# Performance work log

Hardware: AMD Instinct MI355X
Metric: run time of the kernel (lower is better)

## Reference

```python
import math
import jax
import jax.numpy as jnp
from jax import lax

D_MODEL = 2048
BATCH = 2
SEQ = 16384
DEPTH = 2

GRID_W = 64
CTX_LEN = 256
ROPE_THETA = 10000.0
Q_BLOCK = 128
NORM_EPS = 1e-6
NEG_INF = -1e30

N_BRANCHES = 4
BRANCH_WIDTH = D_MODEL // 4
MLSTM_HEADS = 4
MLSTM_DV = BRANCH_WIDTH // MLSTM_HEADS
MLSTM_DK = MLSTM_DV // 2
MLSTM_CHUNK = 128
DIFF_HEADS = 4
DIFF_D = BRANCH_WIDTH // (2 * DIFF_HEADS)
SWA_HEADS = 8
SWA_KV_HEADS = 2
SWA_D = BRANCH_WIDTH // SWA_HEADS
SWA_WINDOW = 128
GQA_HEADS = 4
GQA_KV_HEADS = 2
GQA_D = BRANCH_WIDTH // GQA_HEADS
FFN_HIDDEN = -(-8 * D_MODEL // (3 * 256)) * 256

IN_SPLITS = (
    MLSTM_HEADS * MLSTM_DK,
    MLSTM_HEADS * MLSTM_DK,
    MLSTM_HEADS * MLSTM_DV,
    MLSTM_HEADS * MLSTM_DV,
    4 * MLSTM_HEADS,
    DIFF_HEADS * 2 * DIFF_D,
    DIFF_HEADS * 2 * DIFF_D,
    DIFF_HEADS * 2 * DIFF_D,
    SWA_HEADS * SWA_D,
    SWA_KV_HEADS * SWA_D,
    SWA_KV_HEADS * SWA_D,
    GQA_HEADS * GQA_D,
    GQA_KV_HEADS * GQA_D,
    GQA_KV_HEADS * GQA_D,
    N_BRANCHES * D_MODEL,
)
D_IN = sum(IN_SPLITS)


def rms_norm(x, g):
    xf = x.astype(jnp.float32)
    y = xf * lax.rsqrt(jnp.mean(xf * xf, axis=-1, keepdims=True) + NORM_EPS)
    return (y * g.astype(jnp.float32)).astype(x.dtype)


def modulate(h, shift, scale):
    return h * (1 + scale) + shift


def split_cols(p):
    offsets = []
    acc = 0
    for s in IN_SPLITS[:-1]:
        acc += s
        offsets.append(acc)
    return jnp.split(p, offsets, axis=-1)


def axial_rope_tables(rows, head_dim):
    row = jnp.repeat(jnp.arange(rows, dtype=jnp.float32), GRID_W)
    col = jnp.tile(jnp.arange(GRID_W, dtype=jnp.float32), rows)
    n_freq = head_dim // 4
    inv = ROPE_THETA ** (-jnp.arange(n_freq, dtype=jnp.float32) / n_freq)
    ang = jnp.stack([row[:, None] * inv, col[:, None] * inv], axis=1)
    return jnp.cos(ang), jnp.sin(ang)


def apply_rope(x, cos, sin):
    b, n, h, d = x.shape
    xr = x.reshape(b, n, h, 2, 2, d // 4)
    x1, x2 = xr[..., 0, :], xr[..., 1, :]
    c = cos[None, :, None].astype(x.dtype)
    s = sin[None, :, None].astype(x.dtype)
    return jnp.stack([x1 * c - x2 * s, x2 * c + x1 * s], axis=-2).reshape(b, n, h, d)


def dense_gqa(q, k, v, sink=None):
    b, nq, hq, d = q.shape
    hkv, dv = k.shape[2], v.shape[-1]
    g = hq // hkv
    nb = nq // Q_BLOCK
    qb = q.reshape(b, nb, Q_BLOCK, hkv, g, d).transpose(1, 0, 2, 3, 4, 5)
    scale = d ** -0.5

    def block(qblk):
        s = jnp.einsum("bqhgd,bkhd->bhgqk", qblk, k).astype(jnp.float32) * scale
        if sink is not None:
            sk = jnp.broadcast_to(sink.astype(jnp.float32).reshape(1, hkv, g, 1, 1), s.shape[:-1] + (1,))
            p = jax.nn.softmax(jnp.concatenate([s, sk], axis=-1), axis=-1)[..., :-1]
        else:
            p = jax.nn.softmax(s, axis=-1)
        return jnp.einsum("bhgqk,bkhd->bqhgd", p.astype(v.dtype), v)

    o = lax.map(block, qb)
    return o.transpose(1, 0, 2, 3, 4, 5).reshape(b, nq, hq, dv)


def window_attention(q, k, v, k_ctx, v_ctx, sink):
    b, n, hq, d = q.shape
    hkv = k.shape[2]
    g = hq // hkv
    nb = n // Q_BLOCK
    nc = k_ctx.shape[1]
    span = Q_BLOCK + 2 * SWA_WINDOW
    pad = ((0, 0), (SWA_WINDOW, SWA_WINDOW), (0, 0), (0, 0))
    k_pad = jnp.pad(k, pad)
    v_pad = jnp.pad(v, pad)
    qb = q.reshape(b, nb, Q_BLOCK, hkv, g, d).transpose(1, 0, 2, 3, 4, 5)
    scale = d ** -0.5
    sink_l = sink.astype(jnp.float32).reshape(1, hkv, g, 1, 1)

    def block(args):
        j, qblk = args
        start = j * Q_BLOCK
        kb = lax.dynamic_slice_in_dim(k_pad, start, span, axis=1)
        vb = lax.dynamic_slice_in_dim(v_pad, start, span, axis=1)
        qpos = start + jnp.arange(Q_BLOCK)
        kpos = start - SWA_WINDOW + jnp.arange(span)
        valid = (jnp.abs(qpos[:, None] - kpos[None, :]) <= SWA_WINDOW) & (kpos[None, :] >= 0) & (kpos[None, :] < n)
        s_band = jnp.einsum("bqhgd,bkhd->bhgqk", qblk, kb).astype(jnp.float32) * scale
        s_band = jnp.where(valid, s_band, NEG_INF)
        s_ctx = jnp.einsum("bqhgd,bkhd->bhgqk", qblk, k_ctx).astype(jnp.float32) * scale
        s_sink = jnp.broadcast_to(sink_l, s_ctx.shape[:-1] + (1,))
        p = jax.nn.softmax(jnp.concatenate([s_ctx, s_band, s_sink], axis=-1), axis=-1).astype(v.dtype)
        return (jnp.einsum("bhgqk,bkhd->bqhgd", p[..., :nc], v_ctx)
                + jnp.einsum("bhgqk,bkhd->bqhgd", p[..., nc:nc + span], vb))

    o = lax.map(block, (jnp.arange(nb), qb))
    return o.transpose(1, 0, 2, 3, 4, 5).reshape(b, n, hq, v.shape[-1])


def diff_attention(q, k, v, lam):
    b, nq, h, _, d = q.shape
    nb = nq // Q_BLOCK
    qb = q.reshape(b, nb, Q_BLOCK, h, 2, d).transpose(1, 0, 2, 3, 4, 5)
    scale = d ** -0.5
    lam_f = lam.astype(jnp.float32)[None, :, None, None]

    def block(qblk):
        s = jnp.einsum("bqhmd,bkhmd->bhmqk", qblk, k).astype(jnp.float32) * scale
        p = jax.nn.softmax(s, axis=-1)
        a = p[:, :, 0] - lam_f * p[:, :, 1]
        return jnp.einsum("bhqk,bkhe->bqhe", a.astype(v.dtype), v)

    o = lax.map(block, qb)
    return o.transpose(1, 0, 2, 3, 4).reshape(b, nq, h, v.shape[-1])


def mlstm_chunked(q, k, v, ig, lf, state):
    b, n, h, dk = q.shape
    dv = v.shape[-1]
    L = MLSTM_CHUNK
    nc = n // L

    def to_chunks(a):
        a = a.astype(jnp.float32).reshape((b, nc, L, h) + a.shape[3:])
        return jnp.moveaxis(a, 2, 3).swapaxes(0, 1)

    xs = (to_chunks(q), to_chunks(k) * (dk ** -0.5), to_chunks(v), to_chunks(ig), to_chunks(lf))
    tril = jnp.tril(jnp.ones((L, L), dtype=bool))

    def step(carry, inp):
        C, nv, m = carry
        qc, kc, vc, ic, fc = inp
        bcum = jnp.cumsum(fc, axis=-1)
        dmat = bcum[..., :, None] - bcum[..., None, :] + ic[..., None, :]
        dmat = jnp.where(tril, dmat, NEG_INF)
        inter = bcum + m[..., None]
        m_t = jnp.maximum(inter, jnp.max(dmat, axis=-1))
        w_intra = jnp.exp(dmat - m_t[..., None])
        w_inter = jnp.exp(inter - m_t)
        s = jnp.einsum("bhtd,bhsd->bhts", qc, kc) * w_intra
        num = (w_inter[..., None] * jnp.einsum("bhvd,bhtd->bhtv", C, qc)
               + jnp.einsum("bhts,bhsv->bhtv", s, vc))
        den = w_inter * jnp.einsum("bhd,bhtd->bht", nv, qc) + jnp.sum(s, axis=-1)
        hout = num / jnp.maximum(jnp.abs(den), jnp.exp(-m_t))[..., None]
        b_last = bcum[..., -1]
        log_w = b_last[..., None] - bcum + ic
        m_new = jnp.maximum(b_last + m, jnp.max(log_w, axis=-1))
        decay = jnp.exp(b_last + m - m_new)
        w_s = jnp.exp(log_w - m_new[..., None])
        C_new = decay[..., None, None] * C + jnp.einsum("bhs,bhsv,bhsd->bhvd", w_s, vc, kc)
        n_new = decay[..., None] * nv + jnp.einsum("bhs,bhsd->bhd", w_s, kc)
        return (C_new, n_new, m_new), hout

    state, hs = lax.scan(step, state, xs)
    hs = jnp.moveaxis(hs.swapaxes(0, 1), 2, 3).reshape(b, n, h, dv)
    return hs.astype(v.dtype), state


def mlstm_mixer(pc, pl, gate_b, norm_g, ctx_out):
    def prep(p):
        q, k, v, o, gt = p
        b, n = q.shape[:2]
        q = q.reshape(b, n, MLSTM_HEADS, MLSTM_DK)
        k = k.reshape(b, n, MLSTM_HEADS, MLSTM_DK)
        v = v.reshape(b, n, MLSTM_HEADS, MLSTM_DV)
        gt = gt.astype(jnp.float32).reshape(b, n, 4, MLSTM_HEADS) + gate_b.astype(jnp.float32)
        fwd = (q, k, v, gt[:, :, 0], jax.nn.log_sigmoid(gt[:, :, 1]))
        bwd = tuple(jnp.flip(a, axis=1) for a in (q, k, v, gt[:, :, 2], jax.nn.log_sigmoid(gt[:, :, 3])))
        return fwd, bwd, o

    fc, bc, oc = prep(pc)
    fl, bl, ol = prep(pl)
    b = ol.shape[0]
    zero = (jnp.zeros((b, MLSTM_HEADS, MLSTM_DV, MLSTM_DK), jnp.float32),
            jnp.zeros((b, MLSTM_HEADS, MLSTM_DK), jnp.float32),
            jnp.zeros((b, MLSTM_HEADS), jnp.float32))
    hc_f, st_f = mlstm_chunked(*fc, zero)
    hl_f, _ = mlstm_chunked(*fl, st_f)
    hc_b, st_b = mlstm_chunked(*bc, zero)
    hl_b, _ = mlstm_chunked(*bl, st_b)
    g = norm_g.reshape(MLSTM_HEADS, MLSTM_DV)

    def finish(h, o):
        bb, n = h.shape[:2]
        h = rms_norm(h, g).reshape(bb, n, MLSTM_HEADS * MLSTM_DV)
        return h * jax.nn.sigmoid(o)

    yl = finish(hl_f + jnp.flip(hl_b, axis=1), ol)
    yc = finish(hc_f + jnp.flip(hc_b, axis=1), oc) if ctx_out else None
    return yc, yl


def diff_mixer(pc, pl, lam_params, norm_g, lam_init, rope, ctx_out):
    def heads(p):
        q, k, v = p
        b, n = q.shape[:2]
        return (q.reshape(b, n, 2 * DIFF_HEADS, DIFF_D),
                k.reshape(b, n, 2 * DIFF_HEADS, DIFF_D),
                v.reshape(b, n, DIFF_HEADS, 2 * DIFF_D))

    qc, kc, vc = heads(pc)
    ql, kl, vl = heads(pl)
    ql = apply_rope(ql, *rope)
    kl = apply_rope(kl, *rope)

    def pair(a):
        return a.reshape(a.shape[0], a.shape[1], DIFF_HEADS, 2, DIFF_D)

    lp = lam_params.astype(jnp.float32)
    lam = jnp.exp(jnp.sum(lp[0] * lp[1], axis=-1)) - jnp.exp(jnp.sum(lp[2] * lp[3], axis=-1)) + lam_init
    g = norm_g.reshape(DIFF_HEADS, 2 * DIFF_D)

    def finish(o):
        b, n = o.shape[:2]
        return (rms_norm(o, g) * (1.0 - lam_init)).reshape(b, n, DIFF_HEADS * 2 * DIFF_D)

    k_all = jnp.concatenate([pair(kc), pair(kl)], axis=1)
    v_all = jnp.concatenate([vc, vl], axis=1)
    yl = finish(diff_attention(pair(ql), k_all, v_all, lam))
    yc = finish(diff_attention(pair(qc), pair(kc), vc, lam)) if ctx_out else None
    return yc, yl


def swa_mixer(pc, pl, sink, rope, ctx_out):
    def heads(p):
        q, k, v = p
        b, n = q.shape[:2]
        return (q.reshape(b, n, SWA_HEADS, SWA_D),
                k.reshape(b, n, SWA_KV_HEADS, SWA_D),
                v.reshape(b, n, SWA_KV_HEADS, SWA_D))

    qc, kc, vc = heads(pc)
    ql, kl, vl = heads(pl)
# ... rest of the reference not shown
```

## Files before the change

kernel.hip:

```cpp
#include <hip/hip_runtime.h>
#include <hip/hip_bf16.h>
#include <hip/hip_cooperative_groups.h>
#include <cstdio>
#include <cstdint>
namespace cg = cooperative_groups;

constexpr int DM = 2048, NBATCH = 2, SEQ = 16384, CTX = 256, DEPTH = 2;
constexpr int TPB = SEQ + CTX;
constexpr int MROWS = NBATCH * TPB;
constexpr int DIN = 13072, NMIX = 4880, PP = 5120;
constexpr int FF = 5632;
constexpr int C_MQ = 0, C_MK = 256, C_MV = 512, C_MO = 1024, C_MG = 1536, C_DQ = 1552, C_DK = 2064, C_DV = 2576, C_SQ = 3088, C_SK = 3600, C_SV = 3728,
              C_GQ = 3856, C_GK = 4368, C_GV = 4624;
constexpr int NCHUNK = TPB / 128;
constexpr float NORM_EPS = 1e-6f;

constexpr size_t MiB = 1u << 20;
constexpr size_t WS_MODP = 0;
constexpr size_t WS_MOD = 5 * MiB;
constexpr size_t WS_ROPE = 5 * MiB + 512 * 1024;
constexpr size_t WS_LAM = 5 * MiB + 768 * 1024;
constexpr size_t WS_MSC = 6 * MiB;
constexpr size_t WS_NST = 6 * MiB + 512 * 1024;
constexpr size_t WS_W = 8 * MiB;
// ... 649 lines not shown
__device__ __forceinline__ void s1_phase(const Frame& F, CArgsP0 a, int l) {
    if (l == 0) {
        const float* modp = (const float*)(F.ws + WS_MODP); float* mod = (float*)(F.ws + WS_MOD); const float* adab = a->in[5];
        for (int idx = blockIdx.x * 512 + F.tid; idx < 2 * 3 * 12288; idx += F.G * 512) {
            const int l2 = idx / (3 * 12288), rem = idx - l2 * 3 * 12288, w = rem / 12288, j = rem - w * 12288;
            float s = adab[l2 * 12288 + j];
#pragma unroll
            for (int ks = 0; ks < 16; ++ks) s += modp[(size_t)((l2 * 16 + ks) * 3 + w) * 12288 + j];
            mod[idx] = s;
        }
    }
    float* scr = (float*)F.lds + F.wave * (64 * 33);
    const float* w_in = a->in[7] + (size_t)l * DM * DIN; const float* w_br = a->in[15] + (size_t)l * 4 * 512 * DM; const float* w_out = a->in[16] + (size_t)l * DM * DM;
    const float* w_up = a->in[18] + (size_t)l * DM * 2 * FF; const float* w_dn = a->in[19] + (size_t)l * FF * DM;
    constexpr int I_IN = 32 * (PP / 32), I_G = 32 * (8192 / 32), I_B = 4 * 8 * 64, I_O = 32 * 64, I_U = 32 * (2 * FF / 32), I_D = (FF / 64) * 64;
    constexpr int NITEMS = I_IN + I_G + I_B + I_O + I_U + I_D;
    for (int it = F.gw; it < NITEMS; it += F.NGW) {
        int r = it;
        if (r < I_IN) { const int nblk = PP / 32; transpose_item<1>(w_in, DIN, DM, (bf16raw*)(F.ws + WS_WIN), r / nblk, r % nblk, scr, F.lane); continue; } r -= I_IN;
        if (r < I_G) { const int nblk = 8192 / 32; transpose_item<2>(w_in, DIN, DM, (bf16raw*)(F.ws + WS_WG), r / nblk, r % nblk, scr, F.lane); continue; } r -= I_G;
        if (r < I_B) { const int i = r / 512, rr = r % 512; transpose_item<0>(w_br + (size_t)i * 512 * DM, DM, 512, (bf16raw*)(F.ws + WS_WB) + (size_t)i * DM * 512, rr / 64, rr % 64, scr, F.lane); continue; } r -= I_B;
        if (r < I_O) { transpose_item<0>(w_out, DM, DM, (bf16raw*)(F.ws + WS_WOUT), r / 64, r % 64, scr, F.lane); continue; } r -= I_O;
        if (r < I_U) { const int nblk = 2 * FF / 32; transpose_item<3>(w_up, 2 * FF, DM, (bf16raw*)(F.ws + WS_WUP), r / nblk, r % nblk, scr, F.lane); continue; } r -= I_U;
        transpose_item<0>(w_dn, DM, FF, (bf16raw*)(F.ws + WS_WDN), r / 64, r % 64, scr, F.lane);
    }
}

__device__ __forceinline__ void norm_mod_phase(const Frame& F, const XPtr xin, const float* __restrict__ gam, const float* __restrict__ modl, int shi, int sci, bf16raw* __restrict__ out) {
    constexpr int RPW = 17;
    int curw = -1; f32x4_t ca[8], cb[8];
    const int rbeg = F.gw * RPW, rend = (rbeg + RPW < MROWS) ? rbeg + RPW : MROWS;
    for (int r = rbeg; r < rend; ++r) {
        const int b = r / TPB, t = r - b * TPB, w = (t < CTX) ? 2 : b;
        if (w != curw) { curw = w;
#pragma unroll
            for (int j = 0; j < 8; ++j) { const int col = 4 * F.lane + 256 * j; const f32x4_t g = *(const f32x4_t*)(gam + col), sc = *(const f32x4_t*)(modl + (size_t)w * 12288 + sci * 2048 + col);
                ca[j] = g * (sc + 1.0f); cb[j] = *(const f32x4_t*)(modl + (size_t)w * 12288 + shi * 2048 + col); } }
        const f32x4_t* xr = (const f32x4_t*)xin.row(r) + F.lane;
        f32x4_t v[8]; float s = 0.f;
#pragma unroll
        for (int j = 0; j < 8; ++j) { v[j] = xr[64 * j]; s += (v[j].x * v[j].x + v[j].y * v[j].y) + (v[j].z * v[j].z + v[j].w * v[j].w); }
        const float rstd = 1.0f / sqrtf(wave_sum(s) * (1.f / DM) + NORM_EPS);
        u32x2_t* o8 = (u32x2_t*)(out + (size_t)r * DM) + F.lane;
#pragma unroll
        for (int j = 0; j < 8; ++j) { const f32x4_t y = v[j] * rstd * ca[j] + cb[j]; u32x2_t w2; w2.x = pk2(y.x, y.y); w2.y = pk2(y.z, y.w); o8[64 * j] = w2; }
    }
}
__device__ __forceinline__ void final_norm_phase(const Frame& F, float* x, const float* __restrict__ gam) {
    for (int r = F.gw; r < NBATCH * SEQ; r += F.NGW) {
        f32x4_t* xr = (f32x4_t*)(x + (size_t)r * DM) + F.lane; f32x4_t v[8]; float s = 0.f;
#pragma unroll
        for (int j = 0; j < 8; ++j) { v[j] = xr[64 * j]; s += (v[j].x * v[j].x + v[j].y * v[j].y) + (v[j].z * v[j].z + v[j].w * v[j].w); }
        const float rstd = 1.0f / sqrtf(wave_sum(s) * (1.f / DM) + NORM_EPS);
#pragma unroll
        for (int j = 0; j < 8; ++j) xr[64 * j] = v[j] * rstd * *(const f32x4_t*)(gam + 4 * F.lane + 256 * j);
    }
}

__device__ __forceinline__ void rope_phase(const Frame& F, bf16raw* P, const float* __restrict__ qg, const float* __restrict__ kg) {
    const float* tab = (const float*)(F.ws + WS_ROPE);
    for (int r = F.gw; r < MROWS; r += F.NGW) {
        const int b = r / TPB, t = r - b * TPB; const bool latent = t >= CTX; const int pos = t - CTX, prow = pos >> 6, pcol = pos & 63;
        bf16raw* Pr = P + (size_t)r * PP;
#pragma unroll
        for (int pass = 0; pass < 3; ++pass) {
            const int vp = pass * 64 + F.lane; const bool act = vp < 152;
            int x1c = 0, x2c = 0, f0 = 0, axis = 0, hcol = 0; bool d128 = false; const float* gn = qg;
            if (vp < 48) { d128 = true; const int v2 = (vp < 32) ? vp : vp - 32; const int head = v2 >> 3, i = v2 & 7; axis = i >> 2; const int j = i & 3; f0 = 8 * j;
                const int base = ((vp < 32) ? C_GQ : C_GK) + head * 128 + axis * 64; x1c = base + 8 * j; x2c = x1c + 32; hcol = axis * 64 + 8 * j; gn = (vp < 32) ? qg : kg; }
            else if (act) { const int v3 = vp - 48, seg = v3 >> 5, w = v3 & 31, head = w >> 2, i = w & 3; axis = i >> 1; const int j = i & 1; f0 = 8 * j;
                const int sb = (seg == 0) ? C_DQ : (seg == 1) ? C_DK : (seg == 2) ? C_SQ : C_SK; const int base = sb + head * 64 + axis * 32; x1c = base + 8 * j; x2c = x1c + 16; }
            float x1[8], x2[8]; float ss = 0.f;
            if (act && (d128 || latent)) { unpack8(*(const u32x4_t*)(Pr + x1c), x1); unpack8(*(const u32x4_t*)(Pr + x2c), x2); }
            else {
#pragma unroll
                for (int e = 0; e < 8; ++e) { x1[e] = 0.f; x2[e] = 0.f; } }
            if (pass == 0) {
#pragma unroll
                for (int e = 0; e < 8; ++e) ss += x1[e] * x1[e] + x2[e] * x2[e];
                ss += __shfl_xor(ss, 1); ss += __shfl_xor(ss, 2); ss += __shfl_xor(ss, 4);
                if (d128) { const float rstd = 1.0f / sqrtf(ss * (1.f / 128.f) + NORM_EPS);
#pragma unroll
                    for (int e = 0; e < 8; ++e) { x1[e] = x1[e] * rstd * gn[hcol + e]; x2[e] = x2[e] * rstd * gn[hcol + 32 + e]; } }
            }
            if (act && latent) {
                const int p = axis ? pcol : prow;
                const float* ct = d128 ? tab + 8192 + p * 32 + f0 : tab + p * 16 + f0; const float* st = d128 ? tab + 16384 + p * 32 + f0 : tab + 4096 + p * 16 + f0;
#pragma unroll
                for (int e = 0; e < 8; ++e) { const float cc = ct[e], sn = st[e], a1 = x1[e], a2 = x2[e]; x1[e] = a1 * cc - a2 * sn; x2[e] = a2 * cc + a1 * sn; }
            }
            if (act && (d128 || latent)) { *(u32x4_t*)(Pr + x1c) = pack8(x1); *(u32x4_t*)(Pr + x2c) = pack8(x2); }
        }
    }
}

__device__ __forceinline__ int tbmap(int dir, int j) { return dir == 0 ? j : (j == 0 ? 1 : (j == 1 ? 0 : 131 - j)); }
__device__ __forceinline__ float log_sigmoid_f(float x) { return fminf(x, 0.f) - log1pf(expf(-fabsf(x))); }
__device__ __forceinline__ void gate_scan(const bf16raw* __restrict__ P, const float* __restrict__ gb, int r0, int head, int dir, int lane, float (&ig)[2], float (&bc)[2], float& blast) {
    float lf[2];
#pragma unroll
    for (int k = 0; k < 2; ++k) { const int s = 2 * lane + k, tok = dir ? 127 - s : s; const bf16raw* pr = P + (size_t)(r0 + tok) * PP + C_MG;
        ig[k] = bf1(pr[(2 * dir) * 4 + head]) + gb[(2 * dir) * 4 + head]; lf[k] = log_sigmoid_f(bf1(pr[(2 * dir + 1) * 4 + head]) + gb[(2 * dir + 1) * 4 + head]); }
    const float c1 = lf[0] + lf[1]; float v = c1;
#pragma unroll
    for (int o = 1; o < 64; o <<= 1) { const float tt = __shfl_up(v, o); if (lane >= o) v += tt; }
    const float excl = v - c1; bc[0] = excl + lf[0]; bc[1] = excl + c1; blast = __shfl(v, 63);
}
__device__ __forceinline__ void mlstm_a_phase(const Frame& F, const bf16raw* __restrict__ P, const float* __restrict__ gb) {
    float* ks = (float*)F.lds;
    float* vs = ks + 128 * 64;
    float* wts = vs + 128 * 128;
    float* CST = (float*)(F.ws + WS_CST); float* NST = (float*)(F.ws + WS_NST); float* MSC = (float*)(F.ws + WS_MSC);
    for (int u = blockIdx.x; u < 16 * NCHUNK; u += F.G) {
        const int chain = u / NCHUNK, tb = u - chain * NCHUNK, bb = chain >> 3, head = (chain >> 1) & 3, dir = chain & 1;
        const int r0 = bb * TPB + tb * 128;
        __syncthreads();
        if (F.wave == 0) {
            float ig[2], bc[2], bl; gate_scan(P, gb, r0, head, dir, F.lane, ig, bc, bl);
            const float lw0 = bl - bc[0] + ig[0], lw1 = bl - bc[1] + ig[1]; const float ml = wave_max(fmaxf(lw0, lw1));
            const int s0 = 2 * F.lane; wts[dir ? 127 - s0 : s0] = expf(lw0 - ml); wts[dir ? 126 - s0 : s0 + 1] = expf(lw1 - ml);
            if (F.lane == 0) { MSC[chain * NCHUNK + tb] = bl; MSC[16 * NCHUNK + chain * NCHUNK + tb] = ml; }
        }
        __syncthreads();
#pragma unroll
        for (int i = 0; i < 2; ++i) { const int vi = F.tid + 512 * i, tok = vi >> 3, c8 = (vi & 7) * 8; float f[8]; unpack8(*(const u32x4_t*)(P + (size_t)(r0 + tok) * PP + C_MK + head * 64 + c8), f);
            const float w = wts[tok] * 0.125f;
#pragma unroll
            for (int e = 0; e < 8; ++e) ks[tok * 64 + c8 + e] = f[e] * w; }
#pragma unroll
        for (int i = 0; i < 4; ++i) { const int vi = F.tid + 512 * i, tok = vi >> 4, c8 = (vi & 15) * 8; float f[8]; unpack8(*(const u32x4_t*)(P + (size_t)(r0 + tok) * PP + C_MV + head * 128 + c8), f);
#pragma unroll
            for (int e = 0; e < 8; ++e) vs[tok * 128 + c8 + e] = f[e]; }
        __syncthreads();
        const int vg = F.tid & 31, dg = F.tid >> 5;
        f32x4_t acc[4];
#pragma unroll
        for (int i = 0; i < 4; ++i) acc[i] = (f32x4_t){0.f, 0.f, 0.f, 0.f};
#pragma unroll 4
        for (int tok = 0; tok < 128; ++tok) { const f32x4_t vv = *(const f32x4_t*)(vs + tok * 128 + 4 * vg), kv = *(const f32x4_t*)(ks + tok * 64 + 4 * dg);
            acc[0] += kv * vv.x; acc[1] += kv * vv.y; acc[2] += kv * vv.z; acc[3] += kv * vv.w; }
        float* Co = CST + (size_t)(chain * NCHUNK + tb) * 8192;
#pragma unroll
        for (int i = 0; i < 4; ++i) *(f32x4_t*)(Co + (4 * vg + i) * 64 + 4 * dg) = acc[i];
        if (F.tid < 64) { float s = 0.f;
#pragma unroll 8
            for (int tok = 0; tok < 128; ++tok) s += ks[tok * 64 + F.tid];
            NST[(size_t)(chain * NCHUNK + tb) * 64 + F.tid] = s; }
    }
}
__device__ __forceinline__ void mlstm_b_phase(const Frame& F) {
    float* CST = (float*)(F.ws + WS_CST); float* NST = (float*)(F.ws + WS_NST); float* MSC = (float*)(F.ws + WS_MSC);
    const float* BL = MSC; const float* ML = MSC + 16 * NCHUNK; float* MS = MSC + 32 * NCHUNK;
    for (int e = blockIdx.x * 512 + F.tid; e < 16 * 8192; e += F.G * 512) {
        const int chain = e >> 13, idx = e & 8191, dir = chain & 1; const bool hn = idx < 64;
        float C = 0.f, nv = 0.f, m = 0.f;
        for (int j0 = 0; j0 < NCHUNK; j0 += 10) {
            float cl[10], nl[10], bl[10], ml[10];
#pragma unroll
            for (int i = 0; i < 10; ++i) { const int tb = tbmap(dir, j0 + i), ci = chain * NCHUNK + tb; cl[i] = CST[(size_t)ci * 8192 + idx]; nl[i] = hn ? NST[(size_t)ci * 64 + idx] : 0.f; bl[i] = BL[ci]; ml[i] = ML[ci]; }
#pragma unroll
            for (int i = 0; i < 10; ++i) { const int tb = tbmap(dir, j0 + i), ci = chain * NCHUNK + tb;
                CST[(size_t)ci * 8192 + idx] = C; if (hn) NST[(size_t)ci * 64 + idx] = nv; if (idx == 0) MS[ci] = m;
                const float mnew = fmaxf(bl[i] + m, ml[i]); const float dec = expf(bl[i] + m - mnew), wg = expf(ml[i] - mnew);
                C = dec * C + wg * cl[i]; nv = dec * nv + wg * nl[i]; m = mnew; }
        }
    }
}
__device__ __forceinline__ void mlstm_c_unit(const Frame& F, const bf16raw* __restrict__ P, const float* __restrict__ gb, const float* __restrict__ ng, bf16raw* __restrict__ Y, int bb, int head, int tb) {
    constexpr int KP = 72, SP = 132;
    bf16raw* qs = (bf16raw*)F.lds;
    bf16raw* kc = qs + 128 * 64;
    bf16raw* vs = kc + 128 * KP;
    float* Ss = (float*)(vs + 128 * 128);
    float* sm = Ss + 128 * SP;
    float* a_tok = sm, *M_tok = sm + 128, *bc_tok = sm + 256, *nst = sm + 384, *misc = sm + 448;
    const float* CST = (const float*)(F.ws + WS_CST); const float* NST = (const float*)(F.ws + WS_NST); const float* MS = (const float*)(F.ws + WS_MSC) + 32 * NCHUNK;
    const int r0 = bb * TPB + tb * 128;
    int tidl = F.tid; asm volatile("" : "+v"(tidl));
    const int vg = tidl & 15, tg = tidl >> 4;
    float hsum[4][8];
#pragma unroll
    for (int a = 0; a < 4; ++a)
#pragma unroll
        for (int e = 0; e < 8; ++e) hsum[a][e] = 0.f;
    for (int dir = 0; dir < 2; ++dir) {
        const int chain = bb * 8 + head * 2 + dir, ci = chain * NCHUNK + tb;
        __syncthreads();
        int tA = F.tid; asm volatile("" : "+v"(tA));
#pragma unroll
        for (int i = 0; i < 2; ++i) { const int vi = tA + 512 * i, tok = vi >> 3, c8 = (vi & 7) * 8; const bf16raw* pr = P + (size_t)(r0 + tok) * PP + head * 64 + c8;
            *(u32x4_t*)(qs + tok * 64 + c8) = *(const u32x4_t*)(pr + C_MQ); *(u32x4_t*)(kc + tok * KP + c8) = *(const u32x4_t*)(pr + C_MK); }
#pragma unroll
        for (int i = 0; i < 4; ++i) { const int vi = tA + 512 * i, tok = vi >> 4, c8 = (vi & 15) * 8; *(u32x4_t*)(vs + tok * 128 + c8) = *(const u32x4_t*)(P + (size_t)(r0 + tok) * PP + C_MV + head * 128 + c8); }
        const float m_prev = MS[ci];
        if (F.wave == 0) {
            float ig[2], bc[2], bl; gate_scan(P, gb, r0, head, dir, F.lane, ig, bc, bl);
            const float a0 = ig[0] - bc[0], a1 = ig[1] - bc[1];
            const float pm = fmaxf(a0, a1); float v = pm;
#pragma unroll
            for (int o = 1; o < 64; o <<= 1) { const float tt = __shfl_up(v, o); if (F.lane >= o) v = fmaxf(v, tt); }
            float ex = __shfl_up(v, 1); if (F.lane == 0) ex = -3.0e38f;
            const float M0 = fmaxf(m_prev, fmaxf(ex, a0)), M1 = fmaxf(m_prev, fmaxf(ex, pm));
            const int s0 = 2 * F.lane, t0 = dir ? 127 - s0 : s0, t1 = dir ? 126 - s0 : s0 + 1;
            a_tok[t0] = a0; a_tok[t1] = a1; M_tok[t0] = M0; M_tok[t1] = M1; bc_tok[t0] = bc[0]; bc_tok[t1] = bc[1];
        } else if (F.wave == 1) { nst[F.lane] = NST[(size_t)ci * 64 + F.lane]; }
        __syncthreads();
        {
            float sacc[4][8];
#pragma unroll
            for (int a = 0; a < 4; ++a)
#pragma unroll
                for (int i = 0; i < 8; ++i) sacc[a][i] = 0.f;
#pragma unroll 1
            for (int d0 = 0; d0 < 64; d0 += 8) {
                float qf[4][8];
#pragma unroll
                for (int a = 0; a < 4; ++a) unpack8(*(const u32x4_t*)(qs + (4 * tg + a) * 64 + d0), qf[a]);
#pragma unroll
                for (int i = 0; i < 8; ++i) { float kf[8]; unpack8(*(const u32x4_t*)(kc + (vg + 16 * i) * KP + d0), kf);
#pragma unroll
                    for (int a = 0; a < 4; ++a)
#pragma unroll
                        for (int e = 0; e < 8; ++e) sacc[a][i] += qf[a][e] * kf[e]; }
            }
#pragma unroll
            for (int a = 0; a < 4; ++a) { const int t = 4 * tg + a; const float Mt = M_tok[t];
#pragma unroll
                for (int i = 0; i < 8; ++i) { const int s = vg + 16 * i; const bool ok = dir ? (s >= t) : (s <= t);
                    Ss[t * SP + s] = ok ? sacc[a][i] * 0.125f * expf(a_tok[s] - Mt) : 0.f; } }
        }
        __syncthreads();
        {
            const float* Cg = CST + (size_t)ci * 8192;
#pragma unroll
            for (int i = 0; i < 4; ++i) { const int vi = tA + 512 * i, vrow = vi >> 4, c4 = (vi & 15) * 4; const f32x4_t cv = *(const f32x4_t*)(Cg + vrow * 64 + c4);
                u32x2_t w; w.x = pk2(cv.x, cv.y); w.y = pk2(cv.z, cv.w); *(u32x2_t*)(kc + vrow * KP + c4) = w; }
        }
        float num[4][8], rs[4];
#pragma unroll
        for (int a = 0; a < 4; ++a) { rs[a] = 0.f;
#pragma unroll
            for (int e = 0; e < 8; ++e) num[a][e] = 0.f; }
        {
            const int wv16 = 16 * F.wave;
            const int sbeg = dir ? wv16 : 0, send = dir ? 128 : wv16 + 16;
#pragma unroll 1
            for (int s0 = sbeg; s0 < send; s0 += 4) {
                f32x4_t S4[4];
#pragma unroll
                for (int a = 0; a < 4; ++a) S4[a] = *(const f32x4_t*)(Ss + (4 * tg + a) * SP + s0);
#pragma unroll
                for (int ss = 0; ss < 4; ++ss) { float vf[8]; unpack8(*(const u32x4_t*)(vs + (s0 + ss) * 128 + 8 * vg), vf);
#pragma unroll
                    for (int a = 0; a < 4; ++a) { const float sv = S4[a][ss]; rs[a] += sv;
#pragma unroll
                        for (int e = 0; e < 8; ++e) num[a][e] += sv * vf[e]; } }
            }
        }
        __syncthreads();
        {
            float qc[4][8], nq[4];
#pragma unroll
            for (int a = 0; a < 4; ++a) { nq[a] = 0.f;
#pragma unroll
                for (int e = 0; e < 8; ++e) qc[a][e] = 0.f; }
#pragma unroll 1
            for (int d0 = 0; d0 < 64; d0 += 8) {
                float qf[4][8];
#pragma unroll
                for (int a = 0; a < 4; ++a) { unpack8(*(const u32x4_t*)(qs + (4 * tg + a) * 64 + d0), qf[a]);
#pragma unroll
                    for (int e = 0; e < 8; ++e) nq[a] += nst[d0 + e] * qf[a][e]; }
#pragma unroll
                for (int e = 0; e < 8; ++e) { float cf[8]; unpack8(*(const u32x4_t*)(kc + (8 * vg + e) * KP + d0), cf);
#pragma unroll
                    for (int a = 0; a < 4; ++a)
#pragma unroll
                        for (int k = 0; k < 8; ++k) qc[a][e] += cf[k] * qf[a][k]; }
            }
#pragma unroll
            for (int a = 0; a < 4; ++a) { const int t = 4 * tg + a; const float Mt = M_tok[t], winter = expf(m_prev - Mt);
                const float den = winter * nq[a] + rs[a]; const float dn = fmaxf(fabsf(den), expf(-(bc_tok[t] + Mt))); const float inv = 1.0f / dn;
#pragma unroll
                for (int e = 0; e < 8; ++e) hsum[a][e] += (winter * qc[a][e] + num[a][e]) * inv; }
        }
    }
    float gmm[8];
#pragma unroll
    for (int e = 0; e < 8; ++e) gmm[e] = ng[head * 128 + 8 * vg + e];
#pragma unroll
    for (int a = 0; a < 4; ++a) { float ss = 0.f;
#pragma unroll
        for (int e = 0; e < 8; ++e) ss += hsum[a][e] * hsum[a][e];
        ss += __shfl_xor(ss, 1); ss += __shfl_xor(ss, 2); ss += __shfl_xor(ss, 4); ss += __shfl_xor(ss, 8);
        const float rstd = 1.0f / sqrtf(ss * (1.f / 128.f) + NORM_EPS);
        const int row = r0 + 4 * tg + a; float of[8]; unpack8(*(const u32x4_t*)(P + (size_t)row * PP + C_MO + head * 128 + 8 * vg), of);
        float yv[8];
#pragma unroll
        for (int e = 0; e < 8; ++e) yv[e] = hsum[a][e] * rstd * gmm[e] * sigmoid_f(of[e]);
        *(u32x4_t*)(Y + (size_t)row * DM + head * 128 + 8 * vg) = pack8(yv); }
    (void)misc;
}

__device__ __forceinline__ void diff_post_phase(const Frame& F, const bf16raw* __restrict__ T, const float* __restrict__ lam, const float* __restrict__ g, float one_minus, bf16raw* __restrict__ Y) {
    const int h = F.lane >> 4, c8 = (F.lane & 15) * 8; const float lm = lam[h]; float gm[8];
#pragma unroll
    for (int e = 0; e < 8; ++e) gm[e] = g[h * 128 + c8 + e] * one_minus;
    for (int r = F.gw; r < MROWS; r += F.NGW) {
        float o1[8], o2[8]; unpack8(*(const u32x4_t*)(T + (size_t)r * 1024 + (2 * h) * 128 + c8), o1); unpack8(*(const u32x4_t*)(T + (size_t)r * 1024 + (2 * h + 1) * 128 + c8), o2);
        float ss = 0.f;
#pragma unroll
        for (int e = 0; e < 8; ++e) { o1[e] -= lm * o2[e]; ss += o1[e] * o1[e]; }
        ss += __shfl_xor(ss, 1); ss += __shfl_xor(ss, 2); ss += __shfl_xor(ss, 4); ss += __shfl_xor(ss, 8);
        const float rstd = 1.0f / sqrtf(ss * (1.f / 128.f) + NORM_EPS);
#pragma unroll
        for (int e = 0; e < 8; ++e) o1[e] *= rstd * gm[e];
        *(u32x4_t*)(Y + (size_t)r * DM + 512 + h * 128 + c8) = pack8(o1);
    }
}

__device__ __forceinline__ void mixer_phase(const Frame& F, CArgsP0 a, int l) {
    const hbf16* P = (const hbf16*)(F.ws + WS_P); hbf16* Yb = (hbf16*)(F.ws + WS_Y); hbf16* DT = (hbf16*)(F.ws + WS_DTMP);
    REPX(1) if (MX_MASK & 1) for (int k = F.vcu; k < 1536; k += F.G) {
        const int i = k >> 8, rem = k & 255, xcd = rem >> 5, idx = rem & 31;
        __syncthreads();
        if (i < 4) { const int id = xcd * 4 + i, combo = id >> 1, qb = (id & 1) * 32 + idx, bb = combo >> 3, sh = combo & 7, h = sh >> 1, m = sh & 1;
            const long rq = (long)bb * TPB + CTX + qb * 256, rk = (long)bb * TPB;
            att::attn_dense_body<64, 1024>(P + rq * PP + C_DQ + h * 128 + m * 64, P + rk * PP + C_DK + h * 128, P + rk * PP + C_DV + h * 128, DT + rq * 1024 + sh * 128, TPB, m * 64, F.lds);
        } else { const int id = xcd * 2 + (i - 4), combo = id >> 1, qb = (id & 1) * 32 + idx, bb = combo >> 2, h = combo & 3;
            const long rq = (long)bb * TPB + CTX + qb * 256, rk = (long)bb * TPB;
            att::attn_dense_body<128, DM>(P + rq * PP + C_GQ + h * 128, P + rk * PP + C_GK + (h >> 1) * 128, P + rk * PP + C_GV + (h >> 1) * 128, Yb + rq * DM + 1536 + h * 128, TPB, 0, F.lds);
        }
    }
    if (MX_MASK & 1) for (int k = F.vcu; k < 24; k += F.G) {
        __syncthreads();
        if (k < 16) { const int bb = k >> 3, sh = k & 7, h = sh >> 1, m = sh & 1; const long rq = (long)bb * TPB;
            att::attn_dense_body<64, 1024>(P + rq * PP + C_DQ + h * 128 + m * 64, P + rq * PP + C_DK + h * 128, P + rq * PP + C_DV + h * 128, DT + rq * 1024 + sh * 128, CTX, m * 64, F.lds);
        } else { const int k2 = k - 16, bb = k2 >> 2, h = k2 & 3; const long rq = (long)bb * TPB;
            att::attn_dense_body<128, DM>(P + rq * PP + C_GQ + h * 128, P + rq * PP + C_GK + (h >> 1) * 128, P + rq * PP + C_GV + (h >> 1) * 128, Yb + rq * DM + 1536 + h * 128, CTX, 0, F.lds);
        }
    }
    __syncthreads();
    const float* sinkl = a->in[12] + l * 8;
    REPX(2) if (MX_MASK & 2) for (int k = F.vcu; k < 1040; k += F.G) {
        if (k < 1024) att::swa_unit(P, Yb, k >> 9, (k >> 8) & 1, k & 255, false, sinkl, F.lds);
        else { const int k2 = k - 1024; att::swa_unit(P, Yb, k2 >> 3, (k2 >> 2) & 1, k2 & 3, true, sinkl, F.lds); }
    }
    const float* gb = a->in[8] + l * 16; const float* ng = a->in[9] + l * 512;
    REPX(4) if (MX_MASK & 4) for (int k = F.vcu; k < 8 * NCHUNK; k += F.G) { const int bb = k / (4 * NCHUNK), rem = k - bb * 4 * NCHUNK, head = rem / NCHUNK, tb = rem - head * NCHUNK;
        mlstm_c_unit(F, (const bf16raw*)P, gb, ng, (bf16raw*)Yb, bb, head, tb); }
    __syncthreads();
}

struct RowOrder { pg8::StaticOrder S; int skip;
    __device__ void init(int N, int G, int c, int skip_) { skip = skip_; S.init(skip_ ? NBATCH * SEQ : MROWS, N, G, c); }
    __device__ bool next(int i, pg8::Unit& u) const { if (!S.next(i, u)) return false; if (skip) u.pm += 1 + (u.pm >= 64 ? 1 : 0); return true; }
    __device__ __forceinline__ void a_ready(const pg8::Unit&) const {}
    __device__ __forceinline__ void done(const pg8::Unit&) const {}
};
typedef const __attribute__((address_space(4))) Args* CArgsP;
__device__ __forceinline__ CArgsP get_args() { CArgsP p = (CArgsP)__builtin_amdgcn_kernarg_segment_ptr(); asm volatile("" : "+s"(p)); return p; }
#define PHASE_BEGIN CArgsP ap = get_args(); unsigned char* ws = ap->ws; const Frame F = make_frame(ws, (char*)lds); (void)F;
__global__ void __launch_bounds__(512, 2) fwd_megakernel(Args a_unused) {
    extern __shared__ __attribute__((aligned(16))) unsigned char lds[];
    cg::grid_group grid = cg::this_grid();
    PG8_LAS unsigned char* glds = (PG8_LAS unsigned char*)lds;
    if (threadIdx.x < 16) ((LAS unsigned*)((LAS unsigned char*)lds + LDS_BARST))[threadIdx.x] = 0u;
    __syncthreads();
    { CArgsP ap0 = get_args(); (void)xcd_barrier_post((unsigned*)(ap0->ws + WS_BAR), (volatile LAS unsigned*)((LAS unsigned char*)lds + LDS_BARST)); }
#define GBAR() do { CArgsP apb = get_args(); XcdBarrier xb_; xb_.bar = (unsigned*)(apb->ws + WS_BAR); xb_.x = xb_xcc_id(); xb_.st = (volatile LAS unsigned*)((LAS unsigned char*)lds + LDS_BARST); xcd_barrier(xb_); } while (0)
    REP(1) if (PH_MASK & 1) { PHASE_BEGIN s0_phase(F, ap); }
    grid.sync();
#ifdef EXTRA_SYNCS
    for (int es = 0; es < EXTRA_SYNCS; ++es) GBAR();
#endif
#pragma unroll 1
    for (int l = 0; l < DEPTH; ++l) {
        REP(2) if (PH_MASK & 2) { PHASE_BEGIN s1_phase(F, ap, l); }
        GBAR();
        REP(4) if (PH_MASK & 4) { PHASE_BEGIN const float* modl = (const float*)(ws + WS_MOD) + (size_t)l * 3 * 12288;
            const XPtr xin = (l == 0) ? XPtr{ap->in[0], ap->in[2]} : XPtr{ap->out, (const float*)(ws + WS_XC)};
            norm_mod_phase(F, xin, ap->in[6] + l * DM, modl, 0, 1, (bf16raw*)(ws + WS_H)); }
        GBAR();
        REP(8) if (PH_MASK & 8) { PHASE_BEGIN
            pg8::Gemm g{(const pg8::bf16_t*)(ws + WS_H), (const pg8::bf16_t*)(ws + WS_WIN), MROWS, PP, DM, DM, 0, 0}; pg8::StaticOrder S; S.init(MROWS, PP, F.G, (int)blockIdx.x);
            pg8::EpiBf16<0> E{(pg8::bf16_t*)(ws + WS_P), PP, nullptr, 0, 0, 1.f};
            pg8::gemm_phase<pg8::EpiBf16<0>, pg8::StaticOrder, true, true>(glds, g, S, E);
        }
        GBAR();
        if (PH_MASK & 16) { PHASE_BEGIN rope_phase(F, (bf16raw*)(ws + WS_P), ap->in[13] + l * 128, ap->in[14] + l * 128); }
#ifdef DBL_SCAN
        for (int rs_ = 0; rs_ < 2; ++rs_) {
#endif
        REP(32) if (PH_MASK & 32) { PHASE_BEGIN mlstm_a_phase(F, (const bf16raw*)(ws + WS_P), ap->in[8] + l * 16); }
        GBAR();
        if (PH_MASK & 64) { PHASE_BEGIN mlstm_b_phase(F); }
        GBAR();
#ifdef DBL_SCAN
        }
#endif
        if (PH_MASK & 128) { PHASE_BEGIN mixer_phase(F, ap, l); }
        GBAR();
        REP(256) if (PH_MASK & 256) { PHASE_BEGIN diff_post_phase(F, (const bf16raw*)(ws + WS_DTMP), (const float*)(ws + WS_LAM) + l * 4, ap->in[11] + l * 512, (l == 0) ? 0.8f : 0.64449093241f, (bf16raw*)(ws + WS_Y)); }
        GBAR();
        REP(512) if (PH_MASK & 512) { PHASE_BEGIN
            pg8::Gemm g{(const pg8::bf16_t*)(ws + WS_Y), (const pg8::bf16_t*)(ws + WS_WB), MROWS, 8192, 512, DM, 8, 512}; RowOrder S; S.init(8192, F.G, (int)blockIdx.x, l == DEPTH - 1);
            pg8::EpiBf16<0> E{(pg8::bf16_t*)(ws + WS_BIG), DM, nullptr, DM, (size_t)MROWS * DM, 1.f};
            pg8::gemm_phase<pg8::EpiBf16<0>, RowOrder, true, true>(glds, g, S, E);
        }
        GBAR();
        REP(1024) if (PH_MASK & 1024) { PHASE_BEGIN
            pg8::Gemm g{(const pg8::bf16_t*)(ws + WS_H), (const pg8::bf16_t*)(ws + WS_WG), MROWS, 8192, DM, DM, 0, 0}; RowOrder S; S.init(8192, F.G, (int)blockIdx.x, l == DEPTH - 1);
            pg8::EpiGate E{(const pg8::bf16_t*)(ws + WS_BIG), (pg8::bf16_t*)(ws + WS_Y), (size_t)MROWS * DM};
            pg8::gemm_phase<pg8::EpiGate, RowOrder, true, true>(glds, g, S, E);
        }
        GBAR();
        RESID_LOOP
        if (PH_MASK & 2048) { PHASE_BEGIN
            const float* modl = rr_ ? (const float*)(ws + WS_MOD) + (size_t)l * 3 * 12288 : (const float*)(ws + WS_ZT) - 2 * 2048; float* xc = (float*)(ws + WS_XC);
            pg8::Gemm g{(const pg8::bf16_t*)(ws + WS_Y), (const pg8::bf16_t*)(ws + WS_WOUT), MROWS, DM, DM, DM, 0, 0}; RowOrder S; S.init(DM, F.G, (int)blockIdx.x, l == DEPTH - 1);
            pg8::EpiResid E{(l == 0) ? ap->in[0] : (const float*)ap->out, (l == 0) ? ap->in[2] : (const float*)xc, ap->out, xc, modl, 2};
            pg8::gemm_phase<pg8::EpiResid, RowOrder, true, true>(glds, g, S, E);
        }
        GBAR();
        REP(4) if (PH_MASK & 4) { PHASE_BEGIN const float* modl = (const float*)(ws + WS_MOD) + (size_t)l * 3 * 12288;
            norm_mod_phase(F, XPtr{ap->out, (const float*)(ws + WS_XC)}, ap->in[17] + l * DM, modl, 3, 4, (bf16raw*)(ws + WS_H)); }
        GBAR();
        REP(4096) if (PH_MASK & 4096) { PHASE_BEGIN
            pg8::Gemm g{(const pg8::bf16_t*)(ws + WS_H), (const pg8::bf16_t*)(ws + WS_WUP), MROWS, 2 * FF, DM, DM, 0, 0}; RowOrder S; S.init(2 * FF, F.G, (int)blockIdx.x, l == DEPTH - 1);
            pg8::EpiSwiGLU E{(pg8::bf16_t*)(ws + WS_BIG), FF};
            pg8::gemm_phase<pg8::EpiSwiGLU, RowOrder, true, true>(glds, g, S, E);
        }
        GBAR();
        RESID_LOOP
        if (PH_MASK & 8192) { PHASE_BEGIN
            const float* modl = rr_ ? (const float*)(ws + WS_MOD) + (size_t)l * 3 * 12288 : (const float*)(ws + WS_ZT) - 5 * 2048; float* xc = (float*)(ws + WS_XC);
            pg8::Gemm g{(const pg8::bf16_t*)(ws + WS_BIG), (const pg8::bf16_t*)(ws + WS_WDN), MROWS, DM, FF, FF, 0, 0}; RowOrder S; S.init(DM, F.G, (int)blockIdx.x, l == DEPTH - 1);
            pg8::EpiResid E{ap->out, xc, ap->out, xc, modl, 5};
            pg8::gemm_phase<pg8::EpiResid, RowOrder, true, true>(glds, g, S, E);
        }
        GBAR();
    }
    if (PH_MASK & 16384) { PHASE_BEGIN final_norm_phase(F, ap->out, ap->in[20]); }
}

extern "C" void kernel_launch(void* const* d_in, const int* in_sizes, int n_in, void* d_out, int out_size, void* d_ws, size_t ws_size, hipStream_t stream) {
    static int grid = 0;
    if (grid == 0) {
        if (n_in != 21 || out_size != NBATCH * SEQ * DM || ws_size < WS_END) { fprintf(stderr, "kernel_launch: unexpected shapes: n_in %d out %d ws %zu (need %zu)\n", n_in, out_size, ws_size, (size_t)WS_END); grid = -1; return; }
        int dev = 0, cus = 0, per_cu = 0;
        if (hipGetDevice(&dev) != hipSuccess || hipDeviceGetAttribute(&cus, hipDeviceAttributeMultiprocessorCount, dev) != hipSuccess) { grid = -1; return; }
        if (hipFuncSetAttribute((const void*)fwd_megakernel, hipFuncAttributeMaxDynamicSharedMemorySize, LDS_BYTES) != hipSuccess) { fprintf(stderr, "kernel_launch: hipFuncSetAttribute failed\n"); grid = -1; return; }
        if (hipOccupancyMaxActiveBlocksPerMultiprocessor(&per_cu, (const void*)fwd_megakernel, 512, LDS_BYTES) != hipSuccess || per_cu < 1) per_cu = 1;
        (void)hipGetLastError();
        grid = cus;
        fprintf(stderr, "kernel_launch: cus %d per_cu %d grid %d ws %zu\n", cus, per_cu, grid, ws_size);
    }
    if (grid < 0) return;
    Args a{};
    for (int i = 0; i < 21; ++i) a.in[i] = (const float*)d_in[i];
    a.out = (float*)d_out; a.ws = (unsigned char*)d_ws;
    (void)hipMemsetAsync((char*)d_ws + WS_BAR, 0, XCD_BAR_WORDS * 4, stream);
    void* args[] = {&a};
    const hipError_t e = hipLaunchCooperativeKernel((const void*)fwd_megakernel, dim3(grid), dim3(512), args, LDS_BYTES, stream);
    if (e != hipSuccess) fprintf(stderr, "kernel_launch: cooperative launch failed: %s (grid %d)\n", hipGetErrorString(e), grid);
}
```

Measured before the change: 16.81 ms.

## Rewrite mLSTM chunk output unit to use MFMA matrix instructions

Adds an MFMA-based implementation of the per-chunk mLSTM output computation (inter-chunk state product, intra-chunk QK^T with gate weighting, PV accumulation, bidirectional combine, RMSNorm and output gate) and makes it the default, keeping the old VALU path behind a macro. K, V and chunk states are staged into swizzled LDS and the two directions are split across waves, then merged through LDS. The aim is to move the chunk's matrix work from scalar vector ALU loops onto matrix cores. In exchange it converts the chunk state to bf16 for the MFMA operands and adds extra LDS traffic and barriers.

```diff
diff --git a/kernel.hip b/kernel.hip
--- a/kernel.hip
+++ b/kernel.hip
@@ -975,6 +975,124 @@
     (void)misc;
 }
 
+#define KSWZ64(row, colB) ((row) * 128 + ((colB) ^ (((row) & 7) << 4)))
+__device__ __forceinline__ void mlstm_c_unit_mfma(const Frame& F, const bf16raw* __restrict__ P, const float* __restrict__ gb, const float* __restrict__ ng, bf16raw* __restrict__ Y, int bb, int head, int tb) {
+    using att::bf16x8; using att::f32x16; using att::crow;
+    constexpr int CP = 72;
+    constexpr int L_K = 0, L_V = 16384, L_C = 49152, L_SM = 86016, L_WS = 90112, L_HB = 0, HP = 132;
+    char* lds = F.lds;
+    int tid = F.tid; asm volatile("" : "+v"(tid));
+    const int wid = F.wave, lane = tid & 63, r32 = lane & 31, hi = lane >> 5, dir = wid >> 2, rg = wid & 3;
+    const float* CST = (const float*)(F.ws + WS_CST); const float* NST = (const float*)(F.ws + WS_NST); const float* MS = (const float*)(F.ws + WS_MSC) + 32 * NCHUNK;
+    const int r0 = bb * TPB + tb * 128;
+    float* sm = (float*)(lds + L_SM);
+    float* wsc = (float*)(lds + L_WS) + wid * 64;
+    __syncthreads();
+#pragma unroll
+    for (int i = 0; i < 2; ++i) { const int vi = tid + 512 * i, key = vi >> 3, c8 = (vi & 7) * 8;
+        *(u32x4_t*)(lds + L_K + (key >> 6) * 8192 + KSWZ64(key & 63, c8 * 2)) = *(const u32x4_t*)(P + (size_t)(r0 + key) * PP + C_MK + head * 64 + c8); }
+#pragma unroll
+    for (int i = 0; i < 4; ++i) { const int vi = tid + 512 * i, key = vi >> 4, c8 = (vi & 15) * 8;
+        *(u32x4_t*)(lds + L_V + (key >> 6) * 16384 + att::v_st(key & 63, c8)) = *(const u32x4_t*)(P + (size_t)(r0 + key) * PP + C_MV + head * 128 + c8); }
+#pragma unroll
+    for (int i = 0; i < 8; ++i) { const int vi = tid + 512 * i, d2 = vi >> 11, rem = vi & 2047, vrow = rem >> 4, c4 = (rem & 15) * 4;
+        const int ci2 = (bb * 8 + head * 2 + d2) * NCHUNK + tb; const f32x4_t cv = *(const f32x4_t*)(CST + (size_t)ci2 * 8192 + vrow * 64 + c4);
+        u32x2_t w; w.x = pk2(cv.x, cv.y); w.y = pk2(cv.z, cv.w); *(u32x2_t*)(lds + L_C + d2 * 18432 + (vrow * CP + c4) * 2) = w; }
+    const int chain = bb * 8 + head * 2 + dir, ci = chain * NCHUNK + tb;
+    const float m_prev = MS[ci];
+    float* smd = sm + dir * 448;
+    if (rg == 0) {
+        float ig[2], bc[2], bl; gate_scan(P, gb, r0, head, dir, lane, ig, bc, bl);
+        const float a0 = ig[0] - bc[0], a1 = ig[1] - bc[1]; const float pm = fmaxf(a0, a1); float v = pm;
+#pragma unroll
+        for (int o = 1; o < 64; o <<= 1) { const float tt = __shfl_up(v, o); if (lane >= o) v = fmaxf(v, tt); }
+        float ex = __shfl_up(v, 1); if (lane == 0) ex = -3.0e38f;
+        const float M0 = fmaxf(m_prev, fmaxf(ex, a0)), M1 = fmaxf(m_prev, fmaxf(ex, pm));
+        const int s0 = 2 * lane, t0 = dir ? 127 - s0 : s0, t1 = dir ? 126 - s0 : s0 + 1;
+        smd[t0] = a0; smd[t1] = a1; smd[128 + t0] = M0; smd[128 + t1] = M1; smd[256 + t0] = bc[0]; smd[256 + t1] = bc[1];
+    } else if (rg == 1) { smd[384 + lane] = NST[(size_t)ci * 64 + lane]; }
+    const int tq = 32 * rg + r32;
+    bf16x8 qr[4];
+#pragma unroll
+    for (int d0 = 0; d0 < 4; ++d0) qr[d0] = *reinterpret_cast<const bf16x8*>(P + (size_t)(r0 + tq) * PP + C_MQ + head * 64 + d0 * 16 + hi * 8);
+    __syncthreads();
+    const float Mt = smd[128 + tq], winter = __expf(m_prev - Mt);
+    float nq = 0.f; bf16x8 qs[4];
+#pragma unroll
+    for (int d0 = 0; d0 < 4; ++d0) { float qf[8]; unpack8(__builtin_bit_cast(u32x4_t, qr[d0]), qf); float qw[8];
+#pragma unroll
+        for (int e = 0; e < 8; ++e) { nq += smd[384 + d0 * 16 + hi * 8 + e] * qf[e]; qw[e] = qf[e] * winter; }
+        qs[d0] = __builtin_bit_cast(bf16x8, pack8(qw)); }
+    { auto rr = __builtin_amdgcn_permlane32_swap(__float_as_uint(nq), __float_as_uint(nq), false, false); nq = __uint_as_float(rr[0]) + __uint_as_float(rr[1]); }
+    f32x16 o[4] = {};
+    { const char* cb = lds + L_C + dir * 18432;
+#pragma unroll
+      for (int blk = 0; blk < 4; ++blk)
+#pragma unroll
+        for (int ks = 0; ks < 4; ++ks) { const bf16x8 cf = *reinterpret_cast<const bf16x8*>(cb + ((32 * blk + r32) * CP + 16 * ks + 8 * hi) * 2);
+            o[blk] = __builtin_amdgcn_mfma_f32_32x32x16_bf16(qs[ks], cf, o[blk], 0, 0, 0); } }
+    float rs = 0.f;
+    const int vb0 = (int)(uintptr_t)(lds + L_V) + att::v_rd_base(lane);
+    const int kt_lo = dir ? (rg >= 2 ? 1 : 0) : 0, kt_hi = dir ? 1 : (rg >= 2 ? 1 : 0);
+    for (int kt = kt_lo; kt <= kt_hi; ++kt) {
+        f32x16 p0 = {}, p1 = {};
+        const char* Ks = lds + L_K + kt * 8192;
+#pragma unroll
+        for (int d0 = 0; d0 < 4; ++d0) { const int cbb = (d0 * 16 + hi * 8) * 2;
+            const bf16x8 b0 = *reinterpret_cast<const bf16x8*>(Ks + KSWZ64(r32, cbb)), b1 = *reinterpret_cast<const bf16x8*>(Ks + KSWZ64(32 + r32, cbb));
+            p0 = __builtin_amdgcn_mfma_f32_32x32x16_bf16(b0, qr[d0], p0, 0, 0, 0); p1 = __builtin_amdgcn_mfma_f32_32x32x16_bf16(b1, qr[d0], p1, 0, 0, 0); }
+#pragma unroll
+        for (int r = 0; r < 16; ++r) { const int s0_ = 64 * kt + crow(r, hi), s1_ = s0_ + 32;
+            const bool ok0 = dir ? (s0_ >= tq) : (s0_ <= tq), ok1 = dir ? (s1_ >= tq) : (s1_ <= tq);
+            const float w0 = ok0 ? 0.125f * __expf(smd[s0_] - Mt) : 0.f, w1 = ok1 ? 0.125f * __expf(smd[s1_] - Mt) : 0.f;
+            p0[r] *= w0; p1[r] *= w1; rs += p0[r] + p1[r]; }
+        bf16x8 pa0, pa1, pa2, pa3;
+#define PK4M(Pv, BASE, OUT) do { unsigned a0 = att::cvtpk(Pv[BASE + 0], Pv[BASE + 1]), a1 = att::cvtpk(Pv[BASE + 2], Pv[BASE + 3]);   \
+    unsigned b0 = att::cvtpk(Pv[BASE + 4], Pv[BASE + 5]), b1 = att::cvtpk(Pv[BASE + 6], Pv[BASE + 7]);                              \
+    auto r0_ = __builtin_amdgcn_permlane32_swap(a0, b0, false, false); auto r1_ = __builtin_amdgcn_permlane32_swap(a1, b1, false, false); \
+    u32x4_t w_ = {r0_[0], r1_[0], r0_[1], r1_[1]}; OUT = __builtin_bit_cast(bf16x8, w_); } while (0)
+        PK4M(p0, 0, pa0); PK4M(p0, 8, pa1); PK4M(p1, 0, pa2); PK4M(p1, 8, pa3);
+#undef PK4M
+        __builtin_amdgcn_sched_barrier(0);
+        const int vb = vb0 + kt * 16384;
+        att::pv_one<0>(o[0], vb, pa0, pa1, pa2, pa3); att::pv_one<1>(o[1], vb, pa0, pa1, pa2, pa3); att::pv_one<2>(o[2], vb, pa0, pa1, pa2, pa3); att::pv_one<3>(o[3], vb, pa0, pa1, pa2, pa3);
+    }
+    { auto rr = __builtin_amdgcn_permlane32_swap(__float_as_uint(rs), __float_as_uint(rs), false, false); rs = __uint_as_float(rr[0]) + __uint_as_float(rr[1]); }
+    const float den = winter * nq + rs; const float dn = fmaxf(fabsf(den), __expf(-(smd[256 + tq] + Mt)));
+    if (hi == 0) wsc[r32] = 1.0f / dn;
+    asm volatile("s_waitcnt lgkmcnt(0)" ::: "memory");
+    float inv[16];
+#pragma unroll
+    for (int r = 0; r < 16; ++r) inv[r] = wsc[crow(r, hi)];
+    __syncthreads();
+    float* hb = (float*)(lds + L_HB);
+    if (dir == 1) {
+#pragma unroll
+        for (int blk = 0; blk < 4; ++blk)
+#pragma unroll
+            for (int r = 0; r < 16; ++r) hb[(32 * rg + crow(r, hi)) * HP + 32 * blk + r32] = o[blk][r] * inv[r];
+    }
+    __syncthreads();
+    if (dir == 0) {
+        float ss[16];
+#pragma unroll
+        for (int r = 0; r < 16; ++r) ss[r] = 0.f;
+#pragma unroll
+        for (int blk = 0; blk < 4; ++blk)
+#pragma unroll
+            for (int r = 0; r < 16; ++r) { const float h = o[blk][r] * inv[r] + hb[(32 * rg + crow(r, hi)) * HP + 32 * blk + r32]; o[blk][r] = h; ss[r] += h * h; }
+#pragma unroll
+        for (int r = 0; r < 16; ++r) { float s = ss[r]; s += __shfl_xor(s, 1); s += __shfl_xor(s, 2); s += __shfl_xor(s, 4); s += __shfl_xor(s, 8); s += __shfl_xor(s, 16); ss[r] = 1.0f / sqrtf(s * (1.f / 128.f) + NORM_EPS); }
+#pragma unroll
+        for (int blk = 0; blk < 4; ++blk) { const float gm = ng[head * 128 + 32 * blk + r32];
+#pragma unroll
+            for (int r = 0; r < 16; ++r) { const size_t row = (size_t)(r0 + 32 * rg + crow(r, hi));
+                const float og = bf1(P[row * PP + C_MO + head * 128 + 32 * blk + r32]);
+                const float yv = o[blk][r] * ss[r] * gm * sigmoid_f(og);
+                Y[row * DM + head * 128 + 32 * blk + r32] = (bf16raw)(pk2(yv, 0.f) & 0xffffu); } }
+    }
+}
+
 __device__ __forceinline__ void diff_post_phase(const Frame& F, const bf16raw* __restrict__ T, const float* __restrict__ lam, const float* __restrict__ g, float one_minus, bf16raw* __restrict__ Y) {
     const int h = F.lane >> 4, c8 = (F.lane & 15) * 8; const float lm = lam[h]; float gm[8];
 #pragma unroll
@@ -1021,7 +1139,12 @@
     }
     const float* gb = a->in[8] + l * 16; const float* ng = a->in[9] + l * 512;
     REPX(4) if (MX_MASK & 4) for (int k = F.vcu; k < 8 * NCHUNK; k += F.G) { const int bb = k / (4 * NCHUNK), rem = k - bb * 4 * NCHUNK, head = rem / NCHUNK, tb = rem - head * NCHUNK;
-        mlstm_c_unit(F, (const bf16raw*)P, gb, ng, (bf16raw*)Yb, bb, head, tb); }
+#ifdef MLSTM_VALU
+        mlstm_c_unit(F, (const bf16raw*)P, gb, ng, (bf16raw*)Yb, bb, head, tb);
+#else
+        mlstm_c_unit_mfma(F, (const bf16raw*)P, gb, ng, (bf16raw*)Yb, bb, head, tb);
+#endif
+    }
     __syncthreads();
 }
 
```

Result: faster. 16.32 ms (-2.9%).
